# Kernel tuning notes

Hardware: AMD Instinct MI355X
Metric: run time of the kernel (lower is better)

Reference implementation:

```python
import jax
import jax.numpy as jnp
from jax import lax


D_MODEL = 1024
BATCH = 32
SEQ = 2048
DEPTH = 4

GRID_W = 64
CTX_LEN = 256
CONV_W = 256
GMLP_W = 256
GMLP_GROUPS = 4
CHUNK = 128
N_Q_HEADS = 8
N_KV_HEADS = 2
HEAD_DIM = 64
Q_PER_KV = N_Q_HEADS // N_KV_HEADS
ATTN_W = N_Q_HEADS * HEAD_DIM
KV_W = N_KV_HEADS * HEAD_DIM
WINDOW = 128
BLOCK = 128
ROPE_BASE = 10000.0
N_BRANCH = 3
D_FF = 2816
N_MOD = 9
EPS = 1e-6
NEG_INF = -1e30

OFF_CB = 0
OFF_CC = OFF_CB + CONV_W
OFF_CH = OFF_CC + CONV_W
OFF_GU = OFF_CH + CONV_W
OFF_GV = OFF_GU + GMLP_W
OFF_Q = OFF_GV + GMLP_W
OFF_K = OFF_Q + ATTN_W
OFF_V = OFF_K + KV_W
OFF_GATE = OFF_V + KV_W
PROJ_W = OFF_GATE + N_BRANCH * D_MODEL


def rmsnorm(x, g):
    xf = x.astype(jnp.float32)
    y = xf * lax.rsqrt(jnp.mean(xf * xf, axis=-1, keepdims=True) + EPS)
    return (y * g.astype(jnp.float32)).astype(x.dtype)


def layernorm(x, g, b):
    xf = x.astype(jnp.float32)
    mu = jnp.mean(xf, axis=-1, keepdims=True)
    var = jnp.mean(jnp.square(xf - mu), axis=-1, keepdims=True)
    y = (xf - mu) * lax.rsqrt(var + EPS)
    return (y * g.astype(jnp.float32) + b.astype(jnp.float32)).astype(x.dtype)


def ada_in(t, g, shift, scale):
    return rmsnorm(t, g) * (1 + scale) + shift


def swiglu(z, w_in, w_out):
    a, u = jnp.split(z @ w_in, 2, axis=-1)
    return (jax.nn.silu(a) * u) @ w_out


def short_conv(z, w):
    zp = jnp.pad(z, ((0, 0), (1, 1), (0, 0)))
    return zp[:, :-2] * w[0] + zp[:, 1:-1] * w[1] + zp[:, 2:] * w[2]


def chunk_mlp(u, v, ln_g, ln_b, ws, bs):
    b, n, _ = u.shape
    u = jax.nn.gelu(u)
    v = layernorm(jax.nn.gelu(v), ln_g, ln_b)
    vc = v.reshape(b, n // CHUNK, CHUNK, GMLP_GROUPS, GMLP_W // GMLP_GROUPS)
    s = jnp.einsum('gpq,bcqgd->bcpgd', ws, vc) + bs.T[None, None, :, :, None]
    return u * s.reshape(b, n, GMLP_W)


def axial_rope(n, dtype):
    rows = n // GRID_W
    r, col = jnp.meshgrid(jnp.arange(rows), jnp.arange(GRID_W), indexing='ij')
    r = r.reshape(-1).astype(jnp.float32)
    col = col.reshape(-1).astype(jnp.float32)
    half = HEAD_DIM // 2
    inv = ROPE_BASE ** (-jnp.arange(0, half, 2, dtype=jnp.float32) / half)
    ang_r = r[:, None] * inv[None, :]
    ang_c = col[:, None] * inv[None, :]
    ang = jnp.concatenate([ang_r, ang_r, ang_c, ang_c], axis=-1)
    return jnp.cos(ang).astype(dtype), jnp.sin(ang).astype(dtype)


def apply_rope(x, cos, sin):
    xs = x.reshape(x.shape[:-1] + (2, 2, HEAD_DIM // 4))
    rot = jnp.stack([-xs[..., 1, :], xs[..., 0, :]], axis=-2).reshape(x.shape)
    return x * cos[None, :, None, :] + rot * sin[None, :, None, :]


def head_q(proj, q_g):
    q = proj[..., OFF_Q:OFF_K].reshape(proj.shape[:2] + (N_Q_HEADS, HEAD_DIM))
    return rmsnorm(q, q_g)


def head_kv(pkv, k_g):
    shp = pkv.shape[:2] + (N_KV_HEADS, HEAD_DIM)
    k = rmsnorm(pkv[..., :KV_W].reshape(shp), k_g)
    v = pkv[..., KV_W:].reshape(shp)
    return k, v


def windowed_attention(q, k, v, kc, vc, sink):
    b, n = q.shape[:2]
    nb = n // BLOCK
    scale = HEAD_DIM ** -0.5
    qb = q.reshape(b, nb, BLOCK, N_KV_HEADS, Q_PER_KV, HEAD_DIM).transpose(1, 0, 2, 3, 4, 5)
    pad = ((0, 0), (BLOCK, BLOCK), (0, 0), (0, 0))
    kp = jnp.pad(k, pad).reshape(b, nb + 2, BLOCK, N_KV_HEADS, HEAD_DIM)
    vp = jnp.pad(v, pad).reshape(b, nb + 2, BLOCK, N_KV_HEADS, HEAD_DIM)

    def band(t):
        return jnp.concatenate([t[:, :-2], t[:, 1:-1], t[:, 2:]], axis=2).transpose(1, 0, 2, 3, 4)

    ks, vs = band(kp), band(vp)
    blk = jnp.arange(nb)[:, None, None]
    qpos = blk * BLOCK + jnp.arange(BLOCK)[None, :, None]
    kpos = blk * BLOCK - BLOCK + jnp.arange(3 * BLOCK)[None, None, :]
    mask = (jnp.abs(kpos - qpos) <= WINDOW) & (kpos >= 0) & (kpos < n)
    sink_l = sink.astype(jnp.float32).reshape(1, N_KV_HEADS, Q_PER_KV, 1, 1)
    n_band = 3 * BLOCK

    def one_block(args):
        qblk, kblk, vblk, m = args
        s_lat = jnp.einsum('bqhgd,bkhd->bhgqk', qblk, kblk).astype(jnp.float32) * scale
        s_lat = jnp.where(m[None, None, None], s_lat, NEG_INF)
        s_ctx = jnp.einsum('bqhgd,bkhd->bhgqk', qblk, kc).astype(jnp.float32) * scale
        s_snk = jnp.broadcast_to(sink_l, s_lat.shape[:-1] + (1,))
        p = jax.nn.softmax(jnp.concatenate([s_lat, s_ctx, s_snk], axis=-1), axis=-1)
        p_lat = p[..., :n_band].astype(vblk.dtype)
        p_ctx = p[..., n_band:-1].astype(vblk.dtype)
        return (jnp.einsum('bhgqk,bkhd->bqhgd', p_lat, vblk)
                + jnp.einsum('bhgqk,bkhd->bqhgd', p_ctx, vc))

    o = lax.map(one_block, (qb, ks, vs, mask))
    return o.transpose(1, 0, 2, 3, 4, 5).reshape(b, n, ATTN_W)


def context_attention(q, k, v, sink):
    b, n = q.shape[:2]
    scale = HEAD_DIM ** -0.5
    qg = q.reshape(b, n, N_KV_HEADS, Q_PER_KV, HEAD_DIM)
    s = jnp.einsum('bqhgd,bkhd->bhgqk', qg, k).astype(jnp.float32) * scale
    s_snk = jnp.broadcast_to(sink.astype(jnp.float32).reshape(1, N_KV_HEADS, Q_PER_KV, 1, 1), s.shape[:-1] + (1,))
    p = jax.nn.softmax(jnp.concatenate([s, s_snk], axis=-1), axis=-1)[..., :-1].astype(v.dtype)
    return jnp.einsum('bhgqk,bkhd->bqhgd', p, v).reshape(b, n, ATTN_W)


def mixer_merge(proj, y_attn, conv_w, ln_g, ln_b, ws, bs, b_gate, w_bc, w_bg, w_ba, w_o):
    y_conv = proj[..., OFF_CB:OFF_CC] * short_conv(proj[..., OFF_CC:OFF_CH] * proj[..., OFF_CH:OFF_GU], conv_w)
    y_gmlp = chunk_mlp(proj[..., OFF_GU:OFF_GV], proj[..., OFF_GV:OFF_Q], ln_g, ln_b, ws, bs)
    gates = jax.nn.sigmoid(proj[..., OFF_GATE:].reshape(proj.shape[:2] + (N_BRANCH, D_MODEL)) + b_gate)
    merged = (gates[..., 0, :] * (y_conv @ w_bc)
              + gates[..., 1, :] * (y_gmlp @ w_bg)
              + gates[..., 2, :] * (y_attn @ w_ba))
    return merged @ w_o


def setup_inputs(seed: int = 0) -> dict:
    key = jax.random.key(seed)
    ks = jax.random.split(key, 24)

    def nrm(k, shape, scale):
        return jax.random.normal(k, shape, jnp.float32) * scale

    L = DEPTH
    return {
        'x': nrm(ks[0], (BATCH, SEQ, D_MODEL), 1.0),
        'c': nrm(ks[1], (BATCH, D_MODEL), 1.0),
        'ctx': nrm(ks[2], (BATCH, CTX_LEN, D_MODEL), 1.0),
        'c_ctx': nrm(ks[3], (D_MODEL,), 1.0),
        'w_mod': nrm(ks[4], (L, D_MODEL, N_MOD * D_MODEL), 0.5 * D_MODEL ** -0.5),
        'b_mod': nrm(ks[5], (L, N_MOD * D_MODEL), 0.02),
        'norm_g': 1.0 + nrm(ks[6], (L, 3, D_MODEL), 0.02),
        'ffn_w_in': nrm(ks[7], (L, 2, D_MODEL, 2 * D_FF), D_MODEL ** -0.5),
        'ffn_w_out': nrm(ks[8], (L, 2, D_FF, D_MODEL), D_FF ** -0.5),
        'w_in': nrm(ks[9], (L, D_MODEL, PROJ_W), D_MODEL ** -0.5),
        'b_gate': nrm(ks[10], (L, N_BRANCH, D_MODEL), 0.02),
        'conv_w': nrm(ks[11], (L, 3, CONV_W), 3 ** -0.5),
        'gmlp_ln_g': 1.0 + nrm(ks[12], (L, GMLP_W), 0.02),
        'gmlp_ln_b': nrm(ks[13], (L, GMLP_W), 0.02),
        'gmlp_ws': nrm(ks[14], (L, GMLP_GROUPS, CHUNK, CHUNK), CHUNK ** -0.5),
        'gmlp_bs': 1.0 + nrm(ks[15], (L, GMLP_GROUPS, CHUNK), 0.02),
        'q_norm_g': 1.0 + nrm(ks[16], (L, HEAD_DIM), 0.02),
        'k_norm_g': 1.0 + nrm(ks[17], (L, HEAD_DIM), 0.02),
        'attn_sink': nrm(ks[18], (L, N_Q_HEADS), 0.5),
        'w_branch_conv': nrm(ks[19], (L, CONV_W, D_MODEL), CONV_W ** -0.5),
        'w_branch_gmlp': nrm(ks[20], (L, GMLP_W, D_MODEL), GMLP_W ** -0.5),
        'w_branch_attn': nrm(ks[21], (L, ATTN_W, D_MODEL), ATTN_W ** -0.5),
        'w_out': nrm(ks[22], (L, D_MODEL, D_MODEL), D_MODEL ** -0.5),
    }


def reference(x, c, ctx, c_ctx, w_mod, b_mod, norm_g, ffn_w_in, ffn_w_out, w_in, b_gate, conv_w,
              gmlp_ln_g, gmlp_ln_b, gmlp_ws, gmlp_bs, q_norm_g, k_norm_g, attn_sink,
              w_branch_conv, w_branch_gmlp, w_branch_attn, w_out):
    bsz, n, _ = x.shape
    cos, sin = axial_rope(n, x.dtype)
    sc = jax.nn.silu(c)
    scc = jax.nn.silu(c_ctx)
    h, hc = x, ctx
    for l in range(DEPTH):
        last = l == DEPTH - 1
        mx = (sc @ w_mod[l] + b_mod[l]).reshape(bsz, 1, N_MOD, D_MODEL)
        mc = (scc @ w_mod[l] + b_mod[l]).reshape(N_MOD, D_MODEL)
        branch = (conv_w[l], gmlp_ln_g[l], gmlp_ln_b[l], gmlp_ws[l], gmlp_bs[l], b_gate[l],
                  w_branch_conv[l], w_branch_gmlp[l], w_branch_attn[l], w_out[l])

        h = h + 0.5 * mx[:, :, 2] * swiglu(ada_in(h, norm_g[l, 0], mx[:, :, 0], mx[:, :, 1]), ffn_w_in[l, 0], ffn_w_out[l, 0])
        hc = hc + 0.5 * mc[2] * swiglu(ada_in(hc, norm_g[l, 0], mc[0], mc[1]), ffn_w_in[l, 0], ffn_w_out[l, 0])

        zx = ada_in(h, norm_g[l, 1], mx[:, :, 3], mx[:, :, 4])
        zc = ada_in(hc, norm_g[l, 1], mc[3], mc[4])
        px = zx @ w_in[l]
        qx = apply_rope(head_q(px, q_norm_g[l]), cos, sin)
        kx, vx = head_kv(px[..., OFF_K:OFF_GATE], k_norm_g[l])
        kx = apply_rope(kx, cos, sin)
        if last:
            kc, vc = head_kv(zc @ w_in[l][:, OFF_K:OFF_GATE], k_norm_g[l])
        else:
            pc = zc @ w_in[l]
            kc, vc = head_kv(pc[..., OFF_K:OFF_GATE], k_norm_g[l])
        ya = windowed_attention(qx, kx, vx, kc, vc, attn_sink[l])
        h = h + mx[:, :, 5] * mixer_merge(px, ya, *branch)
        if not last:
            yc = context_attention(head_q(pc, q_norm_g[l]), kc, vc, attn_sink[l])
            hc = hc + mc[5] * mixer_merge(pc, yc, *branch)

        h = h + 0.5 * mx[:, :, 8] * swiglu(ada_in(h, norm_g[l, 2], mx[:, :, 6], mx[:, :, 7]), ffn_w_in[l, 1], ffn_w_out[l, 1])
        if not last:
            hc = hc + 0.5 * mc[8] * swiglu(ada_in(hc, norm_g[l, 2], mc[6], mc[7]), ffn_w_in[l, 1], ffn_w_out[l, 1])
    return h
```

## Files before the change

kernel.hip:

```cpp
#include <hip/hip_runtime.h>
#include <hip/hip_cooperative_groups.h>
#include <cstdio>
namespace cg = cooperative_groups;

#ifndef MK_SINGLE
#define MK_SINGLE 1
#endif

#define LAS __attribute__((address_space(3)))
typedef unsigned short bf16_t;
typedef short bf16x8 __attribute__((ext_vector_type(8)));
typedef short bf16x4 __attribute__((ext_vector_type(4)));
typedef float f32x4 __attribute__((ext_vector_type(4)));
typedef unsigned u32x4 __attribute__((ext_vector_type(4)));
typedef unsigned u32x2 __attribute__((ext_vector_type(2)));
typedef float f32x2 __attribute__((ext_vector_type(2)));

constexpr int D = 1024, NB = 32, SEQ = 2048, NL = 4, CTXL = 256, DFF = 2816, PROJ = 5120, NMOD = 9;
constexpr int T_LAT = NB * SEQ, T_CTX = NB * CTXL, T_ALL = T_LAT + T_CTX;
constexpr int H_LAT = T_LAT / 2, H_CTX = T_CTX / 2, TH = H_LAT + H_CTX;
constexpr int TILES_H = TH / 256, TILES_HL = H_LAT / 256;
constexpr int OFF_CB = 0, OFF_CC = 256, OFF_CH = 512, OFF_GU = 768, OFF_GV = 1024, OFF_Q = 1280, OFF_K = 1792, OFF_V = 1920, OFF_GATE = 2048;
constexpr float EPS = 1e-6f;
constexpr float LOG2E = 1.4426950408889634f;

enum { I_X = 0, I_C, I_CTX, I_CCTX, I_WMOD, I_BMOD, I_NORMG, I_FFNIN, I_FFNOUT, I_WIN, I_BGATE, I_CONVW, I_LNG, I_LNB, I_GWS, I_GBS, I_QG, I_KG, I_SINK, I_WBC, I_WBG, I_WBA, I_WOUT, N_IN };

constexpr size_t W_FIN0 = 0, W_FIN1 = 5767168, W_FOUT0 = 11534336, W_FOUT1 = 14417920, W_WIN = 17301504, W_WB = 22544384, W_WO = 23592960, W_GWS = 24641536, W_LAYER = 24707072;
constexpr size_t WS_WT = 0;
constexpr size_t WS_MOD = WS_WT + NL * W_LAYER * 2;
constexpr size_t WS_ROPE = WS_MOD + (size_t)NL * 33 * 9216 * 4;
constexpr size_t WS_HC = WS_ROPE + 8192;
constexpr size_t WS_A = WS_HC + (size_t)T_CTX * D * 4;
constexpr size_t WS_R1 = WS_A + (size_t)T_ALL * D * 2;
constexpr size_t WS_VTL = WS_R1 + (size_t)T_ALL * DFF * 2;
constexpr size_t WS_VTC = WS_VTL + (size_t)16 * 2 * 64 * 2048 * 2;
constexpr size_t WS_BAR = WS_VTC + (size_t)16 * 2 * 64 * 256 * 2;
constexpr size_t WS_H = WS_BAR + 16384;
constexpr size_t WS_END = WS_H + (size_t)T_ALL * D * 2;

constexpr int LDS_BYTES = 143360;
constexpr int N_PHASES = 1 + 17 * NL;

struct Params {
    const float* in[N_IN];
    float* out;
    unsigned char* ws;
    int ph_lo, ph_hi;
};

__device__ __forceinline__ unsigned cvt_pk_bf16(float lo, float hi) { unsigned r; asm volatile("v_cvt_pk_bf16_f32 %0, %1, %2" : "=v"(r) : "v"(lo), "v"(hi)); return r; }
__device__ __forceinline__ int tid_opaque() { int t = threadIdx.x; asm volatile("" : "+v"(t)); return t; }
__device__ __forceinline__ int bid_opaque() { int b = blockIdx.x; asm volatile("" : "+s"(b)); return b; }
__device__ __forceinline__ float bf_lo(unsigned w) { return __uint_as_float(w << 16); }
__device__ __forceinline__ float bf_hi(unsigned w) { return __uint_as_float(w & 0xffff0000u); }
__device__ __forceinline__ float fast_rcp(float x) { return __builtin_amdgcn_rcpf(x); }
__device__ __forceinline__ float fast_exp2(float x) { return __builtin_amdgcn_exp2f(x); }
__device__ __forceinline__ float sigmoidf_(float x) { return fast_rcp(1.0f + fast_exp2(-x * LOG2E)); }
__device__ __forceinline__ float siluf_(float x) { return x * sigmoidf_(x); }
__device__ __forceinline__ float gelu_tanh(float x) { const float z = 0.7978845608028654f * (x + 0.044715f * x * x * x); return x * sigmoidf_(2.0f * z); }
__device__ __forceinline__ float shx(float v, int m, int lane) { return __int_as_float(__builtin_amdgcn_ds_bpermute((lane ^ m) << 2, __float_as_int(v))); }
__device__ __forceinline__ float wave_sum(float v, int lane) {
    v += shx(v, 1, lane); v += shx(v, 2, lane); v += shx(v, 4, lane); v += shx(v, 8, lane); v += shx(v, 16, lane); v += shx(v, 32, lane); return v;
}
__device__ __forceinline__ void unpack8(const u32x4 w, float (&f)[8]) {
    f[0] = bf_lo(w.x); f[1] = bf_hi(w.x); f[2] = bf_lo(w.y); f[3] = bf_hi(w.y); f[4] = bf_lo(w.z); f[5] = bf_hi(w.z); f[6] = bf_lo(w.w); f[7] = bf_hi(w.w);
}
__device__ __forceinline__ u32x4 pack8(const float (&f)[8]) {
    u32x4 w; w.x = cvt_pk_bf16(f[0], f[1]); w.y = cvt_pk_bf16(f[2], f[3]); w.z = cvt_pk_bf16(f[4], f[5]); w.w = cvt_pk_bf16(f[6], f[7]); return w;
}

struct RowMap { size_t row0; int is_ctx; int modrow; };
__device__ __forceinline__ RowMap map_row(int u) {
    const int s = u / TH, v = u - s * TH; RowMap r;
    if (v < H_LAT) { r.row0 = (size_t)s * H_LAT + v; r.is_ctx = 0; r.modrow = (int)(r.row0 >> 11); }
    else { r.row0 = (size_t)s * H_CTX + (v - H_LAT); r.is_ctx = 1; r.modrow = 32; }
    return r;
}

namespace pg8 {
constexpr int BM = 256, BK = 64, HALF = 128, HTB = HALF * BK * 2, STAGE_BYTES = 8 * HTB, NXCD = 8, WGM = 8;
__device__ __forceinline__ int lds_byte(int r, int c) { const int st = (r >> 4) * 2 + (c >> 5), rr = r & 15, cc = c & 31, ob = rr * 64 + cc * 2; return st * 1024 + (ob ^ (((ob >> 9) & 1) << 5)); }
__device__ __forceinline__ void stage_rc(int b, int& R, int& C) { const int st = b / 1024, sb = b % 1024, swz = sb ^ (((sb >> 9) & 1) << 5); R = (st >> 1) * 16 + swz / 64; C = (st & 1) * 32 + (swz % 64) / 2; }
__device__ __forceinline__ int perm32(int rho) { const int n = rho >> 4, i = rho & 15; return 8 * (i >> 2) + 4 * n + (i & 3); }

struct Unit { int pm, pn; };
struct Gemm { const bf16_t* A; int lda; const bf16_t* Bt; int ldb; int M, N, K; int skip_ctx; };

struct StaticOrder {
    int nM, nN, nwg, G, c, skip;
    __device__ void init(int M, int N, int G_, int c_, int skip_) { nM = M / BM; nN = N / BM; nwg = nM * nN; G = G_; c = c_; skip = skip_; }
    __device__ bool next(int i, Unit& u) const {
        const long L = (long)i * G + c; if (L >= nwg) return false;
        int wgid = (int)L; { const int q = nwg / NXCD, r = nwg % NXCD, xcd = wgid % NXCD, off = wgid / NXCD; wgid = (xcd < r ? xcd * (q + 1) : r * (q + 1) + (xcd - r) * q) + off; }
        const int nig = WGM * nN, gid = wgid / nig, fm = gid * WGM, gsz = (nM - fm) < WGM ? (nM - fm) : WGM;
        u.pm = fm + ((wgid % nig) % gsz); u.pn = (wgid % nig) / gsz; if (skip && u.pm >= TILES_HL) u.pm += TILES_H - TILES_HL; return true;
    }
};

template <class Epi>
__device__ __forceinline__ void gemm_phase(LAS unsigned char* lds, const Gemm g, const Epi& E) {
    const int tid = tid_opaque(), wid = __builtin_amdgcn_readfirstlane(tid >> 6), lane = tid & 63, wr = wid >> 2, wc = wid & 3, fr = lane & 15, fq = lane >> 4;
    const int K = g.K, nt = K / BK;
    StaticOrder S; S.init(g.M, g.N, (int)gridDim.x, bid_opaque(), g.skip_ctx);
    unsigned voffA[2], voffB[2];
#pragma unroll
    for (int i = 0; i < 2; ++i) { int R, C; stage_rc(tid * 16 + i * 8192, R, C); const int Rb = Epi::PERM ? ((R & ~31) + perm32(R & 31)) : R;
        voffA[i] = (unsigned)(R * g.lda + C) * 2u; voffB[i] = (unsigned)(Rb * g.ldb + C) * 2u; }
    const size_t kstep = (size_t)(BK * 2);
    const size_t hstepA = (size_t)HALF * g.lda * 2, hstepB = (size_t)HALF * g.ldb * 2;
    const size_t tstepA = 2 * hstepA, tstepB = 2 * hstepB;
    const unsigned ldsw = (unsigned)wid * 1024u;
    const int aoff = lds_byte(wr * 64 + fr, fq * 8), boff = lds_byte(wc * 32 + fr, fq * 8);
#define PG8_SA(b, h) (((b) * 2 + (h)) * HTB)
#define PG8_SB(b, h) ((4 + (b) * 2 + (h)) * HTB)
#define PG8_STAGE(bufoff, gbase, voff) do { _Pragma("unroll") for (int _i = 0; _i < 2; ++_i) \
        __builtin_amdgcn_global_load_lds((const unsigned*)((const char*)(gbase) + (voff)[_i]), (LAS unsigned*)(lds + (bufoff) + ldsw + _i * 8192), 16, 0, 0); } while (0)
#define PG8_LDA(dst, b, h) do { _Pragma("unroll") for (int m = 0; m < 4; ++m) _Pragma("unroll") for (int k = 0; k < 2; ++k) dst[m][k] = *(const LAS bf16x8*)(lds + PG8_SA(b, h) + aoff + m * 2048 + k * 1024); } while (0)
#define PG8_LDB(dst, b, h) do { _Pragma("unroll") for (int n = 0; n < 2; ++n) _Pragma("unroll") for (int k = 0; k < 2; ++k) dst[n][k] = *(const LAS bf16x8*)(lds + PG8_SB(b, h) + boff + n * 2048 + k * 1024); } while (0)
#define PG8_MMA(ai, bj, At, Bt) do { __builtin_amdgcn_s_setprio(1); _Pragma("unroll") for (int m = 0; m < 4; ++m) _Pragma("unroll") for (int n = 0; n < 2; ++n) _Pragma("unroll") for (int k = 0; k < 2; ++k) \
        acc[ai][bj][m][n] = __builtin_amdgcn_mfma_f32_16x16x32_bf16(Bt[n][k], At[m][k], acc[ai][bj][m][n], 0, 0, 0); __builtin_amdgcn_s_setprio(0); } while (0)
#define PG8_WAIT_V(n) asm volatile("s_waitcnt vmcnt(" #n ")" ::: "memory")
#define PG8_WAIT_L(n) asm volatile("s_waitcnt lgkmcnt(" #n ")" ::: "memory")
#define PG8_BAR __builtin_amdgcn_s_barrier()
#define PG8_SCHED __builtin_amdgcn_sched_barrier(0)
#define PG8_KLOOP(TB, TE) for (int t = (TB); t < (TE); t += 2) { \
            const bool last = (t == nt - 2); \
            const char* a1 = cA + (size_t)(t + 1) * kstep; \
            const char* a2 = last ? nA : cA + (size_t)(t + 2) * kstep; const char* b2 = last ? nB : cB + (size_t)(t + 2) * kstep; \
// ... 322 lines not shown
        f32x4 v[NR][4]; float ss[NR];
        if (from_inputs) { const float* x = (rm.is_ctx ? p.in[I_CTX] : p.in[I_X]) + rm.row0 * D;
#pragma unroll
            for (int rr = 0; rr < NR; ++rr)
#pragma unroll
                for (int i = 0; i < 4; ++i) v[rr][i] = *(const f32x4*)(x + rr * D + i * 256 + lane * 4);
        } else { const bf16_t* x = hbuf + (size_t)u * D;
#pragma unroll
            for (int rr = 0; rr < NR; ++rr)
#pragma unroll
                for (int i = 0; i < 4; ++i) { const u32x2 w = *(const u32x2*)(x + rr * D + i * 256 + lane * 4); v[rr][i] = (f32x4){bf_lo(w.x), bf_hi(w.x), bf_lo(w.y), bf_hi(w.y)}; }
        }
        f32x4 gm[4], s0[4];
#pragma unroll
        for (int i = 0; i < 4; ++i) { const int k = i * 256 + lane * 4; gm[i] = *(const f32x4*)(ng + k) * (*(const f32x4*)(sc + k) + 1.0f); s0[i] = *(const f32x4*)(sh + k); }
#pragma unroll
        for (int rr = 0; rr < NR; ++rr) { ss[rr] = 0.f;
#pragma unroll
            for (int i = 0; i < 4; ++i) ss[rr] += v[rr][i][0] * v[rr][i][0] + v[rr][i][1] * v[rr][i][1] + v[rr][i][2] * v[rr][i][2] + v[rr][i][3] * v[rr][i][3]; }
#pragma unroll
        for (int st = 1; st < 64; st <<= 1)
#pragma unroll
            for (int rr = 0; rr < NR; ++rr) ss[rr] += shx(ss[rr], st, lane);
#pragma unroll
        for (int rr = 0; rr < NR; ++rr) { const float rstd = rsqrtf(ss[rr] * (1.0f / D) + EPS);
#pragma unroll
            for (int i = 0; i < 4; ++i) { const int k = i * 256 + lane * 4;
                const f32x4 y = v[rr][i] * rstd * gm[i] + s0[i];
                u32x2 w; w.x = cvt_pk_bf16(y[0], y[1]); w.y = cvt_pk_bf16(y[2], y[3]);
                *(u32x2*)(A + (size_t)(u + rr) * D + k) = w; } }
    }
}

__device__ void phase_prep(const Params& p, int l, LAS unsigned char* lds) {
    const int tid = tid_opaque(), wid = tid >> 6, lane = tid & 63;
    bf16_t* P = (bf16_t*)(p.ws + WS_R1);
    bf16_t* VTL = (bf16_t*)(p.ws + WS_VTL); bf16_t* VTC = (bf16_t*)(p.ws + WS_VTC);
    const float* qg = p.in[I_QG] + l * 64; const float* kg = p.in[I_KG] + l * 64;
    LAS bf16_t* Vs = (LAS bf16_t*)lds;
    const LAS f32x2* rts = (const LAS f32x2*)(lds + 20480);
    __syncthreads();
    *(LAS u32x4*)(lds + 20480 + tid * 16) = *(const u32x4*)(p.ws + WS_ROPE + tid * 16);
    __syncthreads();
    const int c = lane & 7, seg = c >> 2, hf = (c >> 1) & 1, i0 = (c & 1) * 8;
    float gq[8], gk[8];
#pragma unroll
    for (int e = 0; e < 8; ++e) { gq[e] = qg[8 * c + e]; gk[e] = kg[8 * c + e]; }
    for (int it = bid_opaque(); it < TH / 64; it += gridDim.x) {
        const int v0 = it * 64; const bool lat = v0 < H_LAT;
        const int prow = (v0 & (SEQ - 1)) >> 6;
        bf16_t* rowb = P + (size_t)(v0 + wid * 8) * PROJ;
        const int qoff = OFF_Q + (lane >> 3) * 64 + 8 * c, koff = OFF_K + ((lane >> 3) & 1) * 64 + 8 * c;
        u32x4 qr[8], kr[8]; unsigned vr[8];
#pragma unroll
        for (int i = 0; i < 8; ++i) { const bf16_t* rp = rowb + (size_t)i * PROJ; qr[i] = *(const u32x4*)(rp + qoff); kr[i] = *(const u32x4*)(rp + koff); vr[i] = *(const unsigned*)(rp + OFF_V + 2 * lane); }
#pragma unroll
        for (int i = 0; i < 8; ++i) {
            const int rl = wid * 8 + i;
            bf16_t* rowp = rowb + (size_t)i * PROJ;
            const int pp = seg ? rl : prow;
            float cs[8], sn[8];
#pragma unroll
            for (int e = 0; e < 8; ++e) { const f32x2 t2 = rts[pp * 16 + i0 + e]; cs[e] = lat ? t2[0] : 1.0f; sn[e] = lat ? t2[1] : 0.0f; }
            { float x[8]; unpack8(qr[i], x);
              float ss = 0.f;
#pragma unroll
              for (int e = 0; e < 8; ++e) ss += x[e] * x[e];
              ss += shx(ss, 1, lane); ss += shx(ss, 2, lane); ss += shx(ss, 4, lane);
              const float rstd = rsqrtf(ss * (1.0f / 64) + EPS); float o[8];
#pragma unroll
              for (int e = 0; e < 8; ++e) { const float y = x[e] * rstd * gq[e]; const float yp = shx(y, 2, lane);
                  o[e] = (hf ? (y * cs[e] + yp * sn[e]) : (y * cs[e] - yp * sn[e])) * (0.125f * LOG2E); }
              *(u32x4*)(rowp + qoff) = pack8(o); }
            { float x[8]; unpack8(kr[i], x);
              float ss = 0.f;
#pragma unroll
              for (int e = 0; e < 8; ++e) ss += x[e] * x[e];
              ss += shx(ss, 1, lane); ss += shx(ss, 2, lane); ss += shx(ss, 4, lane);
              const float rstd = rsqrtf(ss * (1.0f / 64) + EPS); float o[8];
#pragma unroll
              for (int e = 0; e < 8; ++e) { const float y = x[e] * rstd * gk[e]; const float yp = shx(y, 2, lane);
                  o[e] = hf ? (y * cs[e] + yp * sn[e]) : (y * cs[e] - yp * sn[e]); }
              if (lane < 16) *(u32x4*)(rowp + koff) = pack8(o); }
            { const unsigned w = vr[i];
              Vs[(2 * lane) * 72 + rl] = (bf16_t)(w & 0xffffu); Vs[(2 * lane + 1) * 72 + rl] = (bf16_t)(w >> 16); }
        }
        __syncthreads();
        { const int hd = tid >> 2, ch = tid & 3;
          bf16_t* dst;
          if (lat) { const int bl = v0 >> 11, pos0 = v0 & (SEQ - 1); dst = VTL + ((size_t)bl * 128 + hd) * SEQ + pos0 + ch * 16; }
          else { const int cv = v0 - H_LAT, bl = cv >> 8, pos0 = cv & 255; dst = VTC + ((size_t)bl * 128 + hd) * CTXL + pos0 + ch * 16; }
          const u32x4 a = *(const LAS u32x4*)(Vs + hd * 72 + ch * 16), b = *(const LAS u32x4*)(Vs + hd * 72 + ch * 16 + 8);
          *(u32x4*)dst = a; *(u32x4*)(dst + 8) = b; }
        __syncthreads();
    }
}

struct KeySeg { const bf16_t* K; const bf16_t* Vt; int vstride; int ntiles; int mask; };

__device__ __forceinline__ void attn_item(const Params& p, int l, int hs, int idx) {
    const int tid = tid_opaque(), wid = tid >> 6, lane = tid & 63, fr = lane & 15, fq = lane >> 4;
    const bf16_t* P = (const bf16_t*)(p.ws + WS_R1);
    const bf16_t* VTL = (const bf16_t*)(p.ws + WS_VTL); const bf16_t* VTC = (const bf16_t*)(p.ws + WS_VTC);
    bf16_t* Y = (bf16_t*)(p.ws + WS_A) + (size_t)hs * TH * D;
    int bl, qb, hk; bool lat;
    if (idx < 512) { lat = true; bl = idx >> 5; qb = (idx >> 1) & 15; hk = idx & 1; }
    else { const int j = idx - 512; lat = false; bl = j >> 2; qb = (j >> 1) & 1; hk = j & 1; }
    const int g = wid >> 1, r0 = (wid & 1) * 64, head = hk * 4 + g;
    const int qrow0 = lat ? bl * SEQ + qb * 128 : H_LAT + bl * CTXL + qb * 128;
    const int crow0 = H_LAT + bl * CTXL;
    const bf16_t* vtc = VTC + ((size_t)bl * 2 + hk) * 64 * CTXL;
    const bf16_t* vtl = VTL + ((size_t)bl * 2 + hk) * 64 * SEQ;
    bf16x8 qf[4][2];
    { const bf16_t* qp = P + (size_t)(qrow0 + r0 + fr) * PROJ + OFF_Q + head * 64 + fq * 8;
#pragma unroll
      for (int nq = 0; nq < 4; ++nq)
#pragma unroll
          for (int ks = 0; ks < 2; ++ks) qf[nq][ks] = *(const bf16x8*)(qp + (size_t)nq * 16 * PROJ + ks * 32); }
    f32x4 o[4][4];
#pragma unroll
    for (int a = 0; a < 4; ++a)
#pragma unroll
        for (int b = 0; b < 4; ++b) o[a][b] = (f32x4){0.f, 0.f, 0.f, 0.f};
    const float snk = p.in[I_SINK][l * 8 + head] * LOG2E;
    float mrun[4], lrun[4];
#pragma unroll
    for (int nq = 0; nq < 4; ++nq) { mrun[nq] = snk; lrun[nq] = (fq == 0) ? 1.0f : 0.0f; }

    int lo = 0, nb = 0;
    if (lat) { lo = (qb == 0) ? 4 : (r0 >> 5); const int hi = (qb == 15) ? 8 : (r0 == 0 ? 10 : 12); nb = hi - lo; }
    const int ntot = nb + 8;
    const bf16_t* kband = P + (ptrdiff_t)(bl * SEQ + (qb - 1) * 128) * PROJ + OFF_K + hk * 64 + (size_t)fr * PROJ + fq * 8;
    const bf16_t* kctx = P + (size_t)crow0 * PROJ + OFF_K + hk * 64 + (size_t)fr * PROJ + fq * 8;
    const bf16_t* vband = vtl + (ptrdiff_t)((qb - 1) * 128) + (size_t)fr * SEQ + fq * 4;
    const bf16_t* vctx = vtc + (size_t)fr * CTXL + fq * 4;
    bf16x8 kf[2][2]; bf16x4 vlo[4], vhi[4];
#define ATT_LOAD(i_, KF, VLO, VHI) do { const int _i = (i_); const bool _b = _i < nb; \
        const bf16_t* _kp = _b ? kband + (size_t)(lo + _i) * 32 * PROJ : kctx + (size_t)(_i - nb) * 32 * PROJ; \
        const bf16_t* _vp = _b ? vband + (lo + _i) * 32 : vctx + (_i - nb) * 32; const int _vs = _b ? SEQ : CTXL; \
        _Pragma("unroll") for (int kb = 0; kb < 2; ++kb) _Pragma("unroll") for (int ks = 0; ks < 2; ++ks) KF[kb][ks] = *(const bf16x8*)(_kp + (size_t)kb * 16 * PROJ + ks * 32); \
        _Pragma("unroll") for (int db = 0; db < 4; ++db) { VLO[db] = *(const bf16x4*)(_vp + (size_t)db * 16 * _vs); VHI[db] = *(const bf16x4*)(_vp + (size_t)db * 16 * _vs + 16); } } while (0)
    ATT_LOAD(0, kf, vlo, vhi);
    for (int i = 0; i < ntot; ++i) {
// ... 31 lines not shown
                for (int j = 0; j < 4; ++j) { pv[j] = fast_exp2(s[0][nq][j] - mn); pv[4 + j] = fast_exp2(s[1][nq][j] - mn); ps += pv[j] + pv[4 + j]; }
                lrun[nq] = lrun[nq] * alpha + ps;
                const u32x4 w = pack8(pv); pf[nq] = *(const bf16x8*)&w;
#pragma unroll
                for (int db = 0; db < 4; ++db) o[db][nq] *= alpha;
            }
#pragma unroll
            for (int db = 0; db < 4; ++db) { const bf16x8 vf = (bf16x8){vlo[db][0], vlo[db][1], vlo[db][2], vlo[db][3], vhi[db][0], vhi[db][1], vhi[db][2], vhi[db][3]};
#pragma unroll
                for (int nq = 0; nq < 4; ++nq) o[db][nq] = __builtin_amdgcn_mfma_f32_16x16x32_bf16(vf, pf[nq], o[db][nq], 0, 0, 0); }
        }
#pragma unroll
        for (int kb = 0; kb < 2; ++kb)
#pragma unroll
            for (int ks = 0; ks < 2; ++ks) kf[kb][ks] = kfn[kb][ks];
#pragma unroll
        for (int db = 0; db < 4; ++db) { vlo[db] = vlon[db]; vhi[db] = vhin[db]; }
    }
#undef ATT_LOAD
#pragma unroll
    for (int nq = 0; nq < 4; ++nq) {
        float lt = lrun[nq]; lt += shx(lt, 16, lane); lt += shx(lt, 32, lane);
        const float inv = 1.0f / lt;
        bf16_t* yp = Y + (size_t)(qrow0 + r0 + nq * 16 + fr) * D + 512 + head * 64 + fq * 4;
#pragma unroll
        for (int db = 0; db < 4; ++db) { u32x2 w; w.x = cvt_pk_bf16(o[db][nq][0] * inv, o[db][nq][1] * inv); w.y = cvt_pk_bf16(o[db][nq][2] * inv, o[db][nq][3] * inv);
            *(u32x2*)(yp + db * 16) = w; }
    }
}

__device__ __forceinline__ void gmlp_conv_item(const Params& p, int l, int hs, int chunk, LAS unsigned char* lds) {
    const int tid = tid_opaque(), wid = tid >> 6, lane = tid & 63, fr = lane & 15, fq = lane >> 4;
    const bf16_t* P = (const bf16_t*)(p.ws + WS_R1);
    bf16_t* Y = (bf16_t*)(p.ws + WS_A) + (size_t)hs * TH * D;
    const int v0 = chunk * 128;
    LAS bf16_t* vT = (LAS bf16_t*)lds;
    { const float* cw = p.in[I_CONVW] + (size_t)l * 3 * 256;
      const bool lat = v0 < H_LAT;
#pragma unroll 2
      for (int i = 0; i < 8; ++i) {
          const int id = i * 512 + tid, pt = id >> 5, cc = (id & 31) * 8, v = v0 + pt;
          const int pos = lat ? (v & (SEQ - 1)) : ((v - H_LAT) & (CTXL - 1)), n = lat ? SEQ : CTXL;
          const bf16_t* rp = P + (size_t)v * PROJ + cc;
          float bv[8], c1[8], h1[8], acc[8];
          unpack8(*(const u32x4*)(rp + OFF_CB), bv); unpack8(*(const u32x4*)(rp + OFF_CC), c1); unpack8(*(const u32x4*)(rp + OFF_CH), h1);
          { const f32x4 wa = *(const f32x4*)(cw + 256 + cc), wb = *(const f32x4*)(cw + 256 + cc + 4);
#pragma unroll
            for (int e = 0; e < 8; ++e) acc[e] = c1[e] * h1[e] * (e < 4 ? wa[e & 3] : wb[e & 3]); }
          if (pos > 0) { float c0[8], h0[8]; unpack8(*(const u32x4*)(rp - PROJ + OFF_CC), c0); unpack8(*(const u32x4*)(rp - PROJ + OFF_CH), h0);
              const f32x4 wa = *(const f32x4*)(cw + cc), wb = *(const f32x4*)(cw + cc + 4);
#pragma unroll
              for (int e = 0; e < 8; ++e) acc[e] += c0[e] * h0[e] * (e < 4 ? wa[e & 3] : wb[e & 3]); }
          if (pos < n - 1) { float c2[8], h2[8]; unpack8(*(const u32x4*)(rp + PROJ + OFF_CC), c2); unpack8(*(const u32x4*)(rp + PROJ + OFF_CH), h2);
              const f32x4 wa = *(const f32x4*)(cw + 512 + cc), wb = *(const f32x4*)(cw + 512 + cc + 4);
#pragma unroll
              for (int e = 0; e < 8; ++e) acc[e] += c2[e] * h2[e] * (e < 4 ? wa[e & 3] : wb[e & 3]); }
#pragma unroll
          for (int e = 0; e < 8; ++e) acc[e] *= bv[e];
          *(u32x4*)(Y + (size_t)v * D + cc) = pack8(acc);
      } }
    { const float* lg = p.in[I_LNG] + l * 256 + 4 * lane; const float* lb = p.in[I_LNB] + l * 256 + 4 * lane;
      const f32x4 g4 = *(const f32x4*)lg, b4 = *(const f32x4*)lb;
#pragma unroll
      for (int hb = 0; hb < 2; ++hb) {
          u32x2 w[8]; float x[8][4], sm[8], qv[8];
#pragma unroll
          for (int i = 0; i < 8; ++i) w[i] = *(const u32x2*)(P + (size_t)(v0 + wid * 16 + hb * 8 + i) * PROJ + OFF_GV + 4 * lane);
#pragma unroll
          for (int i = 0; i < 8; ++i) { x[i][0] = gelu_tanh(bf_lo(w[i].x)); x[i][1] = gelu_tanh(bf_hi(w[i].x)); x[i][2] = gelu_tanh(bf_lo(w[i].y)); x[i][3] = gelu_tanh(bf_hi(w[i].y));
              sm[i] = (x[i][0] + x[i][1]) + (x[i][2] + x[i][3]); }
#pragma unroll
          for (int st = 1; st < 64; st <<= 1)
#pragma unroll
              for (int i = 0; i < 8; ++i) sm[i] += shx(sm[i], st, lane);
#pragma unroll
// ... 19 lines not shown
#pragma unroll
          for (int b = 0; b < 4; ++b) acc[a][b] = (f32x4){0.f, 0.f, 0.f, 0.f};
#pragma unroll
      for (int kk = 0; kk < 4; ++kk) {
          bf16x8 af[4], bfr[4];
#pragma unroll
          for (int db = 0; db < 4; ++db) af[db] = *(const LAS bf16x8*)(vT + (g * 64 + db * 16 + fr) * 136 + kk * 32 + fq * 8);
#pragma unroll
          for (int pb = 0; pb < 4; ++pb) bfr[pb] = *(const bf16x8*)(wsb + (size_t)((ph * 4 + pb) * 16 + fr) * 128 + kk * 32 + fq * 8);
#pragma unroll
          for (int db = 0; db < 4; ++db)
#pragma unroll
              for (int pb = 0; pb < 4; ++pb) acc[db][pb] = __builtin_amdgcn_mfma_f32_16x16x32_bf16(af[db], bfr[pb], acc[db][pb], 0, 0, 0);
      }
      const float* bs = p.in[I_GBS] + (size_t)l * 512 + g * 128;
      u32x2 uw[4][4]; float bias[4];
#pragma unroll
      for (int pb = 0; pb < 4; ++pb) { const int pt = (ph * 4 + pb) * 16 + fr; bias[pb] = bs[pt];
          const bf16_t* up = P + (size_t)(v0 + pt) * PROJ + OFF_GU + g * 64 + fq * 4;
#pragma unroll
          for (int db = 0; db < 4; ++db) uw[pb][db] = *(const u32x2*)(up + db * 16); }
#pragma unroll
      for (int pb = 0; pb < 4; ++pb) { const int pt = (ph * 4 + pb) * 16 + fr;
          bf16_t* yp = Y + (size_t)(v0 + pt) * D + 256 + g * 64 + fq * 4;
#pragma unroll
          for (int db = 0; db < 4; ++db) { const u32x2 w = uw[pb][db];
              const float y0 = gelu_tanh(bf_lo(w.x)) * (acc[db][pb][0] + bias[pb]), y1 = gelu_tanh(bf_hi(w.x)) * (acc[db][pb][1] + bias[pb]);
              const float y2 = gelu_tanh(bf_lo(w.y)) * (acc[db][pb][2] + bias[pb]), y3 = gelu_tanh(bf_hi(w.y)) * (acc[db][pb][3] + bias[pb]);
              u32x2 ov; ov.x = cvt_pk_bf16(y0, y1); ov.y = cvt_pk_bf16(y2, y3); *(u32x2*)(yp + db * 16) = ov; } } }
    __syncthreads();
}

__device__ void phase_mixers(const Params& p, int l, int hs, LAS unsigned char* lds, bool skip_ctx) {
    const int n_attn = skip_ctx ? 512 : 576, n_gmlp = skip_ctx ? 256 : 288;
#ifndef SKIP_ATTN
    for (int it = bid_opaque(); it < n_attn; it += gridDim.x) attn_item(p, l, hs, it);
#endif
    __builtin_amdgcn_sched_barrier(0);
#ifndef SKIP_GMLP
    { const int G = (int)gridDim.x; int n3 = n_attn - 2 * G; n3 = n3 < 0 ? 0 : (n3 > G / 2 ? G / 2 : n3);
      const int b = bid_opaque();
      if (b >= n3) for (int it = b - n3; it < n_gmlp; it += G - n3) gmlp_conv_item(p, l, hs, it, lds); }
#endif
}

#define XB_TMO      128
#define XB_XCNT(j)  (256  + 64 * (j))
#define XB_XSUB(j)  (1280 + 64 * (j))
#define XB_XGEN(j)  (2304 + 64 * (j))
#define XB_TOP      3328
#define XB_TOPGEN   3392
#define XCD_BAR_WORDS 3456
#define XB_SPIN_CAP (1u << 22)
__device__ __forceinline__ unsigned xb_ld(unsigned* p)              { return __hip_atomic_load(p, __ATOMIC_RELAXED, __HIP_MEMORY_SCOPE_AGENT); }
__device__ __forceinline__ unsigned xb_add(unsigned* p, unsigned v) { return __hip_atomic_fetch_add(p, v, __ATOMIC_RELAXED, __HIP_MEMORY_SCOPE_AGENT); }
__device__ __forceinline__ unsigned xb_xcc_id() { return (unsigned)__builtin_amdgcn_s_getreg((3 << 11) | 20) & 0xFu; }
#define XB_SPIN(cond, bar) do { unsigned _sp = 0; while (cond) { __builtin_amdgcn_s_sleep(1); \
    if ((++_sp & 255u) == 0u) { if (xb_ld(&(bar)[XB_TMO])) break; if (_sp > XB_SPIN_CAP) { atomicAdd(&(bar)[XB_TMO], 1u); break; } } } } while (0)
__device__ __forceinline__ void xcd_barrier_post(unsigned* bar) { if (threadIdx.x == 0) (void)xb_add(&bar[XB_XCNT(xb_xcc_id())], 1u); }
__device__ __forceinline__ void xcd_barrier_complete(unsigned* bar, unsigned x, unsigned& nloc, unsigned& nx) {
    const unsigned G = gridDim.x * gridDim.y * gridDim.z;
    unsigned sum, cnt, mine, sp = 0u;
    for (;;) {
        sum = 0u; cnt = 0u; mine = 0u;
#pragma unroll
        for (unsigned j = 0; j < 16; ++j) { const unsigned c = xb_ld(&bar[XB_XCNT(j)]); sum += c; cnt += (c > 0u) ? 1u : 0u; mine = (j == x) ? c : mine; }
        if (sum == G) break;
        __builtin_amdgcn_s_sleep(1);
        if ((++sp & 255u) == 0u) { if (xb_ld(&bar[XB_TMO])) break; if (sp > XB_SPIN_CAP) { atomicAdd(&bar[XB_TMO], 1u); break; } }
    }
    nloc = mine > 0u ? mine : 1u; nx = cnt > 0u ? cnt : 1u;
}
__device__ __forceinline__ void xcd_barrier(unsigned* bar, volatile LAS unsigned* st) {
    asm volatile("s_waitcnt vmcnt(0)" ::: "memory");
    __syncthreads();
// ... 32 lines not shown
    const int q = ph - 1, l = q / 17, r = q % 17;
    const bf16_t* W = (const bf16_t*)(p.ws + WS_WT) + (size_t)l * W_LAYER;
    const float* MOD = (const float*)(p.ws + WS_MOD) + (size_t)l * 33 * (NMOD * D);
    bf16_t* HB = (bf16_t*)(p.ws + WS_H);
    const bool first = (l == 0 && r <= 2);
    const bool lastl = (l == NL - 1);
    bf16_t* A = (bf16_t*)(p.ws + WS_A); bf16_t* R1 = (bf16_t*)(p.ws + WS_R1);
    if (r == 0 || r == 3 || r == 14) {
#ifndef SKIP_NORM
 phase_norm(p, l, r == 0 ? 0 : (r == 3 ? 1 : 2), first, lastl && r == 14);
#endif
 return; }
    if (r == 1 || r == 15) {
        const int j = (r == 1) ? 0 : 1;
        const int sk = (lastl && j == 1) ? 1 : 0;
        pg8::Gemm g{A, D, W + (j ? W_FIN1 : W_FIN0), D, sk ? T_LAT : T_ALL, 2 * DFF, D, sk};
        pg8::EpiSwiglu E{R1};
#ifndef SKIP_UP
        pg8::gemm_phase(lds, g, E);
#endif
        return;
    }
    if (r == 2 || r == 16) {
        const int j = (r == 2) ? 0 : 1;
        const int sk = (lastl && j == 1) ? 1 : 0;
        pg8::Gemm g{R1, DFF, W + (j ? W_FOUT1 : W_FOUT0), DFF, sk ? T_LAT : T_ALL, D, DFF, sk};
        pg8::EpiResid E{p.in[I_X], p.in[I_CTX], HB, p.out, MOD, j ? 8 : 2, 0.5f, 0, first ? 0 : ((l == NL - 1 && r == 16) ? 2 : 1)};
#ifndef SKIP_DOWN
        pg8::gemm_phase(lds, g, E);
#endif
        return;
    }
    const int hs = (r - 4) / 5, rr = (r - 4) % 5;
    if (rr == 0) { pg8::Gemm g{A + (size_t)hs * TH * D, D, W + W_WIN, D, TH, PROJ, D, 0}; pg8::EpiBf16 E{R1, PROJ, p.in[I_BGATE] + (size_t)l * 3 * D, OFF_GATE};
#ifndef SKIP_PROJ
 pg8::gemm_phase(lds, g, E);
#endif
 return; }
    if (rr == 1) {
#ifndef SKIP_PREP
 phase_prep(p, l, lds);
#endif
 return; }
    if (rr == 2) {
#ifndef SKIP_MIX
 phase_mixers(p, l, hs, lds, lastl);
#endif
 return; }
    if (rr == 3) { pg8::Gemm g{A + (size_t)hs * TH * D, D, W + W_WB, D, lastl ? H_LAT : TH, D, D, 0}; pg8::EpiBranch E{R1};
#ifndef SKIP_BRANCH
 pg8::gemm_phase(lds, g, E);
#endif
 return; }
    { pg8::Gemm g{R1, PROJ, W + W_WO, D, lastl ? H_LAT : TH, D, D, 0}; pg8::EpiResid E{p.in[I_X], p.in[I_CTX], HB, p.out, MOD, 5, 1.0f, hs * TILES_H, 1};
#ifndef SKIP_OUT
 pg8::gemm_phase(lds, g, E);
#endif
 }
}

__global__ __launch_bounds__(512, 2) void fwd_megakernel(Params p) {
    extern __shared__ __attribute__((aligned(16))) unsigned char shm[];
    LAS unsigned char* lds = (LAS unsigned char*)shm;
#if MK_SINGLE
    volatile LAS unsigned* bst = (volatile LAS unsigned*)(lds + LDS_BYTES - 16);
    if (threadIdx.x == 0) { bst[0] = 0u; bst[1] = 0u; }
    __syncthreads();
    xcd_barrier_post((unsigned*)(p.ws + WS_BAR));
#endif
    for (int ph = p.ph_lo; ph < p.ph_hi; ++ph) {
#if defined(__HIP_DEVICE_COMPILE__)
        const __attribute__((address_space(4))) char* kp = (const __attribute__((address_space(4))) char*)__builtin_amdgcn_kernarg_segment_ptr();
        asm volatile("" : "+s"(kp));
        const Params lp = *(const Params*)(const char*)kp;
#else
        const Params lp = p;
#endif
        run_phase(lp, ph, lds);
#if MK_SINGLE
        if (ph + 1 < lp.ph_hi) {
            if (ph == 0) cg::this_grid().sync();
            else xcd_barrier((unsigned*)(lp.ws + WS_BAR), (volatile LAS unsigned*)(lds + LDS_BYTES - 16));
        }
#endif
    }
}

// ... 29 lines not shown
```

Before: 17.08 ms.

## Split mixer-stage batch unevenly into 14/18 halves instead of equal halves

Replaces the equal two-way split of the batch for the mixer stages with an asymmetric 14/18 split. Projection, prep, mixer, branch and output phases now use per-part row counts and offsets, and the scratch buffers are resized to fit the larger part. The gMLP item distribution is also changed to rotate start indices across blocks instead of excluding some blocks. The aim is to improve tile and work-item quantization and load balance across the persistent grid, at the cost of uneven phase sizes and more complex indexing.

```diff
diff --git a/kernel.hip b/kernel.hip
--- a/kernel.hip
+++ b/kernel.hip
@@ -18,8 +18,13 @@
 
 constexpr int D = 1024, NB = 32, SEQ = 2048, NL = 4, CTXL = 256, DFF = 2816, PROJ = 5120, NMOD = 9;
 constexpr int T_LAT = NB * SEQ, T_CTX = NB * CTXL, T_ALL = T_LAT + T_CTX;
-constexpr int H_LAT = T_LAT / 2, H_CTX = T_CTX / 2, TH = H_LAT + H_CTX;
-constexpr int TILES_H = TH / 256, TILES_HL = H_LAT / 256;
+constexpr int NB0 = 14, NB1 = NB - NB0;
+constexpr int U1 = NB0 * (SEQ + CTXL);
+constexpr int TH_MAX = NB1 * (SEQ + CTXL);
+__host__ __device__ __forceinline__ constexpr int part_nb(int s) { return s ? NB1 : NB0; }
+__host__ __device__ __forceinline__ constexpr int part_lat(int s) { return part_nb(s) * SEQ; }
+__host__ __device__ __forceinline__ constexpr int part_rows(int s) { return part_nb(s) * (SEQ + CTXL); }
+__host__ __device__ __forceinline__ constexpr int part_u0(int s) { return s ? U1 : 0; }
 constexpr int OFF_CB = 0, OFF_CC = 256, OFF_CH = 512, OFF_GU = 768, OFF_GV = 1024, OFF_Q = 1280, OFF_K = 1792, OFF_V = 1920, OFF_GATE = 2048;
 constexpr float EPS = 1e-6f;
 constexpr float LOG2E = 1.4426950408889634f;
@@ -33,9 +38,9 @@
 constexpr size_t WS_HC = WS_ROPE + 8192;
 constexpr size_t WS_A = WS_HC + (size_t)T_CTX * D * 4;
 constexpr size_t WS_R1 = WS_A + (size_t)T_ALL * D * 2;
-constexpr size_t WS_VTL = WS_R1 + (size_t)T_ALL * DFF * 2;
-constexpr size_t WS_VTC = WS_VTL + (size_t)16 * 2 * 64 * 2048 * 2;
-constexpr size_t WS_BAR = WS_VTC + (size_t)16 * 2 * 64 * 256 * 2;
+constexpr size_t WS_VTL = WS_R1 + (size_t)TH_MAX * PROJ * 2;
+constexpr size_t WS_VTC = WS_VTL + (size_t)NB1 * 2 * 64 * 2048 * 2;
+constexpr size_t WS_BAR = WS_VTC + (size_t)NB1 * 2 * 64 * 256 * 2;
 constexpr size_t WS_H = WS_BAR + 16384;
 constexpr size_t WS_END = WS_H + (size_t)T_ALL * D * 2;
 
@@ -72,9 +77,9 @@
 
 struct RowMap { size_t row0; int is_ctx; int modrow; };
 __device__ __forceinline__ RowMap map_row(int u) {
-    const int s = u / TH, v = u - s * TH; RowMap r;
-    if (v < H_LAT) { r.row0 = (size_t)s * H_LAT + v; r.is_ctx = 0; r.modrow = (int)(r.row0 >> 11); }
-    else { r.row0 = (size_t)s * H_CTX + (v - H_LAT); r.is_ctx = 1; r.modrow = 32; }
+    const int s = (u >= U1) ? 1 : 0, v = u - s * U1, latN = part_lat(s); RowMap r;
+    if (v < latN) { r.row0 = (size_t)(s ? NB0 * SEQ : 0) + v; r.is_ctx = 0; r.modrow = (int)(r.row0 >> 11); }
+    else { r.row0 = (size_t)(s ? NB0 * CTXL : 0) + (v - latN); r.is_ctx = 1; r.modrow = 32; }
     return r;
 }
 
@@ -94,7 +99,7 @@
         const long L = (long)i * G + c; if (L >= nwg) return false;
         int wgid = (int)L; { const int q = nwg / NXCD, r = nwg % NXCD, xcd = wgid % NXCD, off = wgid / NXCD; wgid = (xcd < r ? xcd * (q + 1) : r * (q + 1) + (xcd - r) * q) + off; }
         const int nig = WGM * nN, gid = wgid / nig, fm = gid * WGM, gsz = (nM - fm) < WGM ? (nM - fm) : WGM;
-        u.pm = fm + ((wgid % nig) % gsz); u.pn = (wgid % nig) / gsz; if (skip && u.pm >= TILES_HL) u.pm += TILES_H - TILES_HL; return true;
+        u.pm = fm + ((wgid % nig) % gsz); u.pn = (wgid % nig) / gsz; if (skip && u.pm >= NB0 * 8) u.pm += NB0; return true;
     }
 };
 
@@ -483,7 +488,8 @@
     }
 }
 
-__device__ void phase_prep(const Params& p, int l, LAS unsigned char* lds) {
+__device__ void phase_prep(const Params& p, int l, int hs, LAS unsigned char* lds) {
+    const int THp = part_rows(hs), latN = part_lat(hs);
     const int tid = tid_opaque(), wid = tid >> 6, lane = tid & 63;
     bf16_t* P = (bf16_t*)(p.ws + WS_R1);
     bf16_t* VTL = (bf16_t*)(p.ws + WS_VTL); bf16_t* VTC = (bf16_t*)(p.ws + WS_VTC);
@@ -497,8 +503,8 @@
     float gq[8], gk[8];
 #pragma unroll
     for (int e = 0; e < 8; ++e) { gq[e] = qg[8 * c + e]; gk[e] = kg[8 * c + e]; }
-    for (int it = bid_opaque(); it < TH / 64; it += gridDim.x) {
-        const int v0 = it * 64; const bool lat = v0 < H_LAT;
+    for (int it = bid_opaque(); it < THp / 64; it += gridDim.x) {
+        const int v0 = it * 64; const bool lat = v0 < latN;
         const int prow = (v0 & (SEQ - 1)) >> 6;
         bf16_t* rowb = P + (size_t)(v0 + wid * 8) * PROJ;
         const int qoff = OFF_Q + (lane >> 3) * 64 + 8 * c, koff = OFF_K + ((lane >> 3) & 1) * 64 + 8 * c;
@@ -540,7 +546,7 @@
         { const int hd = tid >> 2, ch = tid & 3;
           bf16_t* dst;
           if (lat) { const int bl = v0 >> 11, pos0 = v0 & (SEQ - 1); dst = VTL + ((size_t)bl * 128 + hd) * SEQ + pos0 + ch * 16; }
-          else { const int cv = v0 - H_LAT, bl = cv >> 8, pos0 = cv & 255; dst = VTC + ((size_t)bl * 128 + hd) * CTXL + pos0 + ch * 16; }
+          else { const int cv = v0 - latN, bl = cv >> 8, pos0 = cv & 255; dst = VTC + ((size_t)bl * 128 + hd) * CTXL + pos0 + ch * 16; }
           const u32x4 a = *(const LAS u32x4*)(Vs + hd * 72 + ch * 16), b = *(const LAS u32x4*)(Vs + hd * 72 + ch * 16 + 8);
           *(u32x4*)dst = a; *(u32x4*)(dst + 8) = b; }
         __syncthreads();
@@ -553,13 +559,14 @@
     const int tid = tid_opaque(), wid = tid >> 6, lane = tid & 63, fr = lane & 15, fq = lane >> 4;
     const bf16_t* P = (const bf16_t*)(p.ws + WS_R1);
     const bf16_t* VTL = (const bf16_t*)(p.ws + WS_VTL); const bf16_t* VTC = (const bf16_t*)(p.ws + WS_VTC);
-    bf16_t* Y = (bf16_t*)(p.ws + WS_A) + (size_t)hs * TH * D;
+    bf16_t* Y = (bf16_t*)(p.ws + WS_A) + (size_t)part_u0(hs) * D;
+    const int latN = part_lat(hs), nli = part_nb(hs) * 32;
     int bl, qb, hk; bool lat;
-    if (idx < 512) { lat = true; bl = idx >> 5; qb = (idx >> 1) & 15; hk = idx & 1; }
-    else { const int j = idx - 512; lat = false; bl = j >> 2; qb = (j >> 1) & 1; hk = j & 1; }
+    if (idx < nli) { lat = true; bl = idx >> 5; qb = (idx >> 1) & 15; hk = idx & 1; }
+    else { const int j = idx - nli; lat = false; bl = j >> 2; qb = (j >> 1) & 1; hk = j & 1; }
     const int g = wid >> 1, r0 = (wid & 1) * 64, head = hk * 4 + g;
-    const int qrow0 = lat ? bl * SEQ + qb * 128 : H_LAT + bl * CTXL + qb * 128;
-    const int crow0 = H_LAT + bl * CTXL;
+    const int qrow0 = lat ? bl * SEQ + qb * 128 : latN + bl * CTXL + qb * 128;
+    const int crow0 = latN + bl * CTXL;
     const bf16_t* vtc = VTC + ((size_t)bl * 2 + hk) * 64 * CTXL;
     const bf16_t* vtl = VTL + ((size_t)bl * 2 + hk) * 64 * SEQ;
     bf16x8 qf[4][2];
@@ -657,15 +664,15 @@
 __device__ __forceinline__ void gmlp_conv_item(const Params& p, int l, int hs, int chunk, LAS unsigned char* lds) {
     const int tid = tid_opaque(), wid = tid >> 6, lane = tid & 63, fr = lane & 15, fq = lane >> 4;
     const bf16_t* P = (const bf16_t*)(p.ws + WS_R1);
-    bf16_t* Y = (bf16_t*)(p.ws + WS_A) + (size_t)hs * TH * D;
-    const int v0 = chunk * 128;
+    bf16_t* Y = (bf16_t*)(p.ws + WS_A) + (size_t)part_u0(hs) * D;
+    const int v0 = chunk * 128, latN = part_lat(hs);
     LAS bf16_t* vT = (LAS bf16_t*)lds;
     { const float* cw = p.in[I_CONVW] + (size_t)l * 3 * 256;
-      const bool lat = v0 < H_LAT;
+      const bool lat = v0 < latN;
 #pragma unroll 2
       for (int i = 0; i < 8; ++i) {
           const int id = i * 512 + tid, pt = id >> 5, cc = (id & 31) * 8, v = v0 + pt;
-          const int pos = lat ? (v & (SEQ - 1)) : ((v - H_LAT) & (CTXL - 1)), n = lat ? SEQ : CTXL;
+          const int pos = lat ? (v & (SEQ - 1)) : ((v - latN) & (CTXL - 1)), n = lat ? SEQ : CTXL;
           const bf16_t* rp = P + (size_t)v * PROJ + cc;
           float bv[8], c1[8], h1[8], acc[8];
           unpack8(*(const u32x4*)(rp + OFF_CB), bv); unpack8(*(const u32x4*)(rp + OFF_CC), c1); unpack8(*(const u32x4*)(rp + OFF_CH), h1);
@@ -751,15 +758,14 @@
 }
 
 __device__ void phase_mixers(const Params& p, int l, int hs, LAS unsigned char* lds, bool skip_ctx) {
-    const int n_attn = skip_ctx ? 512 : 576, n_gmlp = skip_ctx ? 256 : 288;
+    const int n_attn = part_nb(hs) * (skip_ctx ? 32 : 36), n_gmlp = (skip_ctx ? part_lat(hs) : part_rows(hs)) / 128;
 #ifndef SKIP_ATTN
     for (int it = bid_opaque(); it < n_attn; it += gridDim.x) attn_item(p, l, hs, it);
 #endif
     __builtin_amdgcn_sched_barrier(0);
 #ifndef SKIP_GMLP
-    { const int G = (int)gridDim.x; int n3 = n_attn - 2 * G; n3 = n3 < 0 ? 0 : (n3 > G / 2 ? G / 2 : n3);
-      const int b = bid_opaque();
-      if (b >= n3) for (int it = b - n3; it < n_gmlp; it += G - n3) gmlp_conv_item(p, l, hs, it, lds); }
+    { const int G = (int)gridDim.x; int n3 = n_attn - 2 * G; n3 = n3 < 0 ? 0 : n3 % G;
+      for (int it = (bid_opaque() - n3 + G) % G; it < n_gmlp; it += G) gmlp_conv_item(p, l, hs, it, lds); }
 #endif
 }
 
@@ -858,14 +864,14 @@
         return;
     }
     const int hs = (r - 4) / 5, rr = (r - 4) % 5;
-    if (rr == 0) { pg8::Gemm g{A + (size_t)hs * TH * D, D, W + W_WIN, D, TH, PROJ, D, 0}; pg8::EpiBf16 E{R1, PROJ, p.in[I_BGATE] + (size_t)l * 3 * D, OFF_GATE};
+    if (rr == 0) { pg8::Gemm g{A + (size_t)part_u0(hs) * D, D, W + W_WIN, D, part_rows(hs), PROJ, D, 0}; pg8::EpiBf16 E{R1, PROJ, p.in[I_BGATE] + (size_t)l * 3 * D, OFF_GATE};
 #ifndef SKIP_PROJ
  pg8::gemm_phase(lds, g, E);
 #endif
  return; }
     if (rr == 1) {
 #ifndef SKIP_PREP
- phase_prep(p, l, lds);
+ phase_prep(p, l, hs, lds);
 #endif
  return; }
     if (rr == 2) {
@@ -873,12 +879,12 @@
  phase_mixers(p, l, hs, lds, lastl);
 #endif
  return; }
-    if (rr == 3) { pg8::Gemm g{A + (size_t)hs * TH * D, D, W + W_WB, D, lastl ? H_LAT : TH, D, D, 0}; pg8::EpiBranch E{R1};
+    if (rr == 3) { pg8::Gemm g{A + (size_t)part_u0(hs) * D, D, W + W_WB, D, lastl ? part_lat(hs) : part_rows(hs), D, D, 0}; pg8::EpiBranch E{R1};
 #ifndef SKIP_BRANCH
  pg8::gemm_phase(lds, g, E);
 #endif
  return; }
-    { pg8::Gemm g{R1, PROJ, W + W_WO, D, lastl ? H_LAT : TH, D, D, 0}; pg8::EpiResid E{p.in[I_X], p.in[I_CTX], HB, p.out, MOD, 5, 1.0f, hs * TILES_H, 1};
+    { pg8::Gemm g{R1, PROJ, W + W_WO, D, lastl ? part_lat(hs) : part_rows(hs), D, D, 0}; pg8::EpiResid E{p.in[I_X], p.in[I_CTX], HB, p.out, MOD, 5, 1.0f, part_u0(hs) / 256, 1};
 #ifndef SKIP_OUT
  pg8::gemm_phase(lds, g, E);
 #endif
```

Measured after the change: 16.99 ms. About the same (-0.6%).
